# Performance work log

Measured on AMD Instinct MI355X. Metric: run time of the kernel, lower is better.

Reference implementation:

```python
"""Hybrid streaming-encoder trunk: DEPTH layers of a Griffin-style parallel-branch block.

Each layer:
  mixer sub-layer : adaLN-modulated pre-RMSNorm -> ONE combined input projection whose columns
                    are partitioned into [stick-breaking q | k | v | conv B | conv C | conv x | gate_A | gate_B]
                    branch A: stick-breaking attention (QK-norm, no softmax, no positional encoding,
                              strictly causal, 128-query blocks over the causal key prefix)
                    branch B: short gated convolution y = B * causal_dwconv3(C * x)
                    each branch projected to D_MODEL, merged by per-channel sigmoid gates,
                    then one output projection, adaLN-gated residual add
  channel sub-layer: adaLN-modulated pre-RMSNorm -> SwiGLU FFN -> adaLN-gated residual add

Inputs : x (BATCH, SEQ, D_MODEL) float32, c (BATCH, D_MODEL) float32, per-layer weights stacked on a
         leading DEPTH axis.
Output : (BATCH, SEQ, D_MODEL)
"""
import math
import jax, jax.numpy as jnp
from jax import lax
import numpy as np

D_MODEL = 1024
BATCH = 4
SEQ = 4096
DEPTH = 2

Q_BLOCK = 128
SB_HEADS = 16
SB_HEAD_DIM = D_MODEL // SB_HEADS
SB_WIDTH = SB_HEADS * SB_HEAD_DIM
CONV_WIDTH = D_MODEL
CONV_K = 3
N_BRANCH = 2
FFN_HIDDEN = -(-8 * D_MODEL // (3 * 256)) * 256
IN_WIDTH = 3 * SB_WIDTH + 3 * CONV_WIDTH + N_BRANCH * D_MODEL
EPS = 1e-6


def rmsnorm(x, g):
    xf = x.astype(jnp.float32)
    y = xf * lax.rsqrt(jnp.mean(xf * xf, axis=-1, keepdims=True) + EPS)
    return (y * g.astype(jnp.float32)).astype(x.dtype)


def stick_breaking_attention(q, k, v):
    """q, k, v: (B, S, H, Dh). Strictly causal stick-breaking attention.
    A[t,s] = sigmoid(z_ts) * prod_{s<j<t} (1 - sigmoid(z_tj)),  z = q.k / sqrt(Dh), s < t.
    Returns (B, S, H*Dh)."""
    b, s_len, h, dh = q.shape
    qh = jnp.transpose(q, (0, 2, 1, 3)).astype(jnp.float32)
    kh = jnp.transpose(k, (0, 2, 1, 3)).astype(jnp.float32)
    vh = jnp.transpose(v, (0, 2, 1, 3)).astype(jnp.float32)
    inv_sqrt = 1.0 / math.sqrt(dh)
    outs = []
    for i in range(s_len // Q_BLOCK):
        t0 = i * Q_BLOCK
        n_keys = t0 + Q_BLOCK
        qb = qh[:, :, t0:t0 + Q_BLOCK]
        kp = kh[:, :, :n_keys]
        vp = vh[:, :, :n_keys]
        z = jnp.einsum('bhqd,bhkd->bhqk', qb, kp) * inv_sqrt
        t_idx = t0 + jnp.arange(Q_BLOCK)[:, None]
        s_idx = jnp.arange(n_keys)[None, :]
        mask = s_idx < t_idx
        log_not = jnp.where(mask, jax.nn.log_sigmoid(-z), 0.0)
        excl = lax.cumsum(log_not, axis=3, reverse=True) - log_not
        log_a = jax.nn.log_sigmoid(z) + excl
        a = jnp.where(mask, jnp.exp(log_a), 0.0)
        outs.append(jnp.einsum('bhqk,bhkd->bhqd', a, vp))
    o = jnp.concatenate(outs, axis=2)
    o = jnp.transpose(o, (0, 2, 1, 3)).reshape(b, s_len, h * dh)
    return o.astype(q.dtype)


def causal_dwconv(x, w):
    """x: (B, S, C), w: (CONV_K, C). Causal (left-padded) depthwise convolution."""
    ch = x.shape[-1]
    return lax.conv_general_dilated(
        x, w[:, None, :].astype(x.dtype), window_strides=(1,),
        padding=[(CONV_K - 1, 0)], dimension_numbers=('NWC', 'WIO', 'NWC'),
        feature_group_count=ch)


def setup_inputs(seed: int = 0) -> dict:
    key = jax.random.key(seed)
    ks = jax.random.split(key, 18)
    f32 = jnp.float32

    def nrm(k, shape, fan_in):
        return jax.random.normal(k, shape, f32) * (fan_in ** -0.5)

    def gain(k, shape):
        return 1.0 + 0.02 * jax.random.normal(k, shape, f32)

    return {
        "x": jax.random.normal(ks[0], (BATCH, SEQ, D_MODEL), f32),
        "c": jax.random.normal(ks[1], (BATCH, D_MODEL), f32),
        "ada_w": nrm(ks[2], (DEPTH, D_MODEL, 6 * D_MODEL), D_MODEL),
        "ada_b": 0.02 * jax.random.normal(ks[3], (DEPTH, 6 * D_MODEL), f32),
        "ln1_g": gain(ks[4], (DEPTH, D_MODEL)),
        "w_in": nrm(ks[5], (DEPTH, D_MODEL, IN_WIDTH), D_MODEL),
        "q_norm_g": gain(ks[6], (DEPTH, SB_HEAD_DIM)),
        "k_norm_g": gain(ks[7], (DEPTH, SB_HEAD_DIM)),
        "conv_w": nrm(ks[8], (DEPTH, CONV_K, CONV_WIDTH), CONV_K),
        "w_branch_a": nrm(ks[9], (DEPTH, SB_WIDTH, D_MODEL), SB_WIDTH),
        "w_branch_b": nrm(ks[10], (DEPTH, CONV_WIDTH, D_MODEL), CONV_WIDTH),
        "w_out": nrm(ks[11], (DEPTH, D_MODEL, D_MODEL), D_MODEL),
        "ln2_g": gain(ks[12], (DEPTH, D_MODEL)),
        "w_ffn_gate": nrm(ks[13], (DEPTH, D_MODEL, FFN_HIDDEN), D_MODEL),
        "w_ffn_up": nrm(ks[14], (DEPTH, D_MODEL, FFN_HIDDEN), D_MODEL),
        "w_ffn_down": nrm(ks[15], (DEPTH, FFN_HIDDEN, D_MODEL), FFN_HIDDEN),
    }


def reference(x, c, ada_w, ada_b, ln1_g, w_in, q_norm_g, k_norm_g, conv_w,
              w_branch_a, w_branch_b, w_out, ln2_g, w_ffn_gate, w_ffn_up, w_ffn_down):
    b, s_len, d = x.shape
    split_at = np.cumsum([SB_WIDTH, SB_WIDTH, SB_WIDTH,
                          CONV_WIDTH, CONV_WIDTH, CONV_WIDTH, D_MODEL])
    c_act = jax.nn.silu(c)
    for l in range(DEPTH):
        mod = c_act @ ada_w[l] + ada_b[l]
        sh1, sc1, g1, sh2, sc2, g2 = [m[:, None, :] for m in jnp.split(mod, 6, axis=-1)]

        h = rmsnorm(x, ln1_g[l]) * (1.0 + sc1) + sh1
        p = h @ w_in[l]
        q, k, v, cb, cc, cx, ga, gb = jnp.split(p, split_at, axis=-1)
        q = rmsnorm(q.reshape(b, s_len, SB_HEADS, SB_HEAD_DIM), q_norm_g[l])
        k = rmsnorm(k.reshape(b, s_len, SB_HEADS, SB_HEAD_DIM), k_norm_g[l])
        v = v.reshape(b, s_len, SB_HEADS, SB_HEAD_DIM)
        y_a = stick_breaking_attention(q, k, v)
        y_b = cb * causal_dwconv(cc * cx, conv_w[l])
        merged = (jax.nn.sigmoid(ga) * (y_a @ w_branch_a[l])
                  + jax.nn.sigmoid(gb) * (y_b @ w_branch_b[l]))
        x = x + g1 * (merged @ w_out[l])

        h = rmsnorm(x, ln2_g[l]) * (1.0 + sc2) + sh2
        f = (jax.nn.silu(h @ w_ffn_gate[l]) * (h @ w_ffn_up[l])) @ w_ffn_down[l]
        x = x + g2 * f
    return x
```

## Files before the change

### kernel.hip

```cpp
#include <hip/hip_runtime.h>
#include <hip/hip_cooperative_groups.h>
#include <cstdio>
#include <cstdint>
namespace cg = cooperative_groups;
#ifndef PROBE_SYNCS
#define PROBE_SYNCS 0
#endif
#ifndef PROBE_DUPP0
#define PROBE_DUPP0 0
#endif
#ifndef PROBE_DUP46
#define PROBE_DUP46 0
#endif
#ifndef PROBE_DUPNORM
#define PROBE_DUPNORM 0
#endif
#ifndef PROBE_NOEXIT
#define PROBE_NOEXIT 0
#endif
#ifndef PROBE_DUPGEMM
#define PROBE_DUPGEMM 0
#endif

#define LAS __attribute__((address_space(3)))
typedef unsigned short bf16_t;
typedef short bf16x8 __attribute__((ext_vector_type(8)));
typedef short s16x4 __attribute__((ext_vector_type(4)));
typedef float f32x4 __attribute__((ext_vector_type(4)));
typedef float f32x16 __attribute__((ext_vector_type(16)));
typedef unsigned u32x4 __attribute__((ext_vector_type(4)));
typedef unsigned u32x2 __attribute__((ext_vector_type(2)));
typedef float f32x2_t __attribute__((ext_vector_type(2)));
typedef __bf16 bf16x2_t __attribute__((ext_vector_type(2)));

constexpr int D = 1024, NB = 4, SEQ = 4096, M = NB * SEQ, NH = 16, HD = 64, FF = 2816, INW = 8192, DEPTH = 2;
constexpr float EPS = 1e-6f;
constexpr float LOG2E = 1.4426950408889634f;
constexpr float C2 = 0.125f * LOG2E;
constexpr int NWAVES = 8, NTHREADS = 512;

constexpr size_t MiB = 1u << 20;
constexpr size_t WS_CTL = 0, CTL_BYTES = 256 * 1024;
constexpr size_t WS_W = 1 * MiB;
constexpr size_t W_IN = 0, W_A = 16 * MiB, W_B = 18 * MiB, W_O = 20 * MiB, W_GU = 22 * MiB, W_D = 33 * MiB, W_LAYER = 38 * MiB + 512 * 1024;
constexpr size_t WS_ACT = 78 * MiB;
constexpr size_t REG = 32 * MiB;
constexpr size_t R_H = WS_ACT, R_A = WS_ACT + REG, R_B = WS_ACT + 2 * REG, R_C = WS_ACT + 3 * REG, R_D = WS_ACT + 4 * REG, WS_END = WS_ACT + 5 * REG;
static_assert(WS_W + 2 * W_LAYER <= WS_ACT, "weights");
static_assert((size_t)M * FF * 2 <= 3 * REG, "ffn hidden fits R_A..R_C");

__device__ __forceinline__ unsigned cvt_pk(float lo, float hi) { f32x2_t v = {lo, hi}; bf16x2_t b = __builtin_convertvector(v, bf16x2_t); return __builtin_bit_cast(unsigned, b); }
__device__ __forceinline__ float bf_lo(unsigned u) { return __uint_as_float(u << 16); }
__device__ __forceinline__ float bf_hi(unsigned u) { return __uint_as_float(u & 0xffff0000u); }
__device__ __forceinline__ float shx(float v, int o, int lane) { return __int_as_float(__builtin_amdgcn_ds_bpermute((lane ^ o) << 2, __float_as_int(v))); }
__device__ __forceinline__ float wave_sum(float v, int lane) {
#pragma unroll
    for (int o = 1; o < 64; o <<= 1) v += shx(v, o, lane);
    return v;
}
__device__ __forceinline__ int lane_id_opaque() { int l; asm volatile("v_mbcnt_lo_u32_b32 %0, -1, 0\n\tv_mbcnt_hi_u32_b32 %0, -1, %0" : "=v"(l)); return l; }
__device__ __forceinline__ float fast_exp2(float x) { return __builtin_amdgcn_exp2f(x); }
__device__ __forceinline__ float fast_log2(float x) { return __builtin_amdgcn_logf(x); }
__device__ __forceinline__ float fast_rcp(float x) { return __builtin_amdgcn_rcpf(x); }
__device__ __forceinline__ float sigmoidf_(float x) { return fast_rcp(1.0f + fast_exp2(-x * LOG2E)); }

namespace pg8 {
constexpr int BM = 256, BK = 64, HALF = 128, HTB = HALF * BK * 2, STAGE_BYTES = 8 * HTB, NXCD = 8, WGM = 8;
__host__ __device__ __forceinline__ int lds_byte(int r, int c) { const int st = (r >> 4) * 2 + (c >> 5), rr = r & 15, cc = c & 31, ob = rr * 64 + cc * 2; return st * 1024 + (ob ^ (((ob >> 9) & 1) << 5)); }
__host__ __device__ __forceinline__ void stage_rc(int b, int& R, int& C) { const int st = b / 1024, sb = b % 1024, swz = sb ^ (((sb >> 9) & 1) << 5); R = (st >> 1) * 16 + swz / 64; C = (st & 1) * 32 + (swz % 64) / 2; }

struct Unit { const char* A; const char* B; int pm, pn, kind; };

struct TileOrder {
    int nM, nN, nwg;
    __device__ __forceinline__ void init(int Mr, int N) { nM = Mr / BM; nN = N / BM; nwg = nM * nN; }
    __device__ __forceinline__ void map(int wgid, int& pm, int& pn) const {
        { const int q = nwg / NXCD, r = nwg % NXCD, xcd = wgid % NXCD, off = wgid / NXCD; wgid = (xcd < r ? xcd * (q + 1) : r * (q + 1) + (xcd - r) * q) + off; }
        const int nig = WGM * nN, gid = wgid / nig, fm = gid * WGM, gsz = (nM - fm) < WGM ? (nM - fm) : WGM;
        pm = fm + ((wgid % nig) % gsz); pn = (wgid % nig) / gsz;
    }
};
struct SchedPlain {
    TileOrder T; int G, c; const char* A; const char* B; size_t tstep;
    __device__ __forceinline__ bool next(int i, Unit& u) const {
        const long L = (long)i * G + c; if (L >= T.nwg) return false;
        T.map((int)L, u.pm, u.pn); u.A = A + (size_t)u.pm * tstep; u.B = B + (size_t)u.pn * tstep; u.kind = 0; return true;
    }
};
struct SchedBranch {
    TileOrder T; int G, c; const char* ws; const char* wl; size_t tstep;
    __device__ __forceinline__ bool next(int i, Unit& u) const {
        const long L = (long)(i >> 2) * G + c; if (L >= T.nwg) return false;
        T.map((int)L, u.pm, u.pn); const int sub = i & 3; u.kind = sub;
        const size_t oa = (sub == 1) ? R_B : ((sub == 3) ? R_A : R_H);
        const size_t ob = (sub == 0) ? (W_IN + (size_t)6144 * D * 2) : (sub == 1) ? W_A : (sub == 2) ? (W_IN + (size_t)7168 * D * 2) : W_B;
        u.A = ws + oa + (size_t)u.pm * tstep; u.B = wl + ob + (size_t)u.pn * tstep; return true;
    }
};

template <class Epi, class Sched>
__device__ __forceinline__ void gemm_phase(LAS unsigned char* lds, const int K, const Sched& S, const Epi& E, const int wid) {
    const int lane = lane_id_opaque(), tid = wid * 64 + lane, wr = wid >> 2, wc = wid & 3, fr = lane & 15, fq = lane >> 4;
    const int nt = K / BK;
    unsigned voff[2];
#pragma unroll
    for (int i = 0; i < 2; ++i) { int R, C; stage_rc(tid * 16 + i * 8192, R, C); voff[i] = (unsigned)(R * K + C) * 2u; }
    const size_t kstep = (size_t)(BK * 2);
    const size_t hstep = (size_t)HALF * K * 2;
    const unsigned ldsw = (unsigned)wid * 1024u;
    const int aoff = lds_byte(wr * 64 + fr, fq * 8), boff = lds_byte(wc * 32 + fr, fq * 8);
#define PG8_SA(b, h) (((b) * 2 + (h)) * HTB)
#define PG8_SB(b, h) ((4 + (b) * 2 + (h)) * HTB)
#define PG8_STAGE(bufoff, gbase) do { _Pragma("unroll") for (int _i = 0; _i < 2; ++_i) \
        __builtin_amdgcn_global_load_lds((const unsigned*)((const char*)(gbase) + voff[_i]), (LAS unsigned*)(lds + (bufoff) + ldsw + _i * 8192), 16, 0, 0); } while (0)
#define PG8_LDA(dst, b, h) do { _Pragma("unroll") for (int m = 0; m < 4; ++m) _Pragma("unroll") for (int k = 0; k < 2; ++k) dst[m][k] = *(const LAS bf16x8*)(lds + PG8_SA(b, h) + aoff + m * 2048 + k * 1024); } while (0)
#define PG8_LDB(dst, b, h) do { _Pragma("unroll") for (int n = 0; n < 2; ++n) _Pragma("unroll") for (int k = 0; k < 2; ++k) dst[n][k] = *(const LAS bf16x8*)(lds + PG8_SB(b, h) + boff + n * 2048 + k * 1024); } while (0)
#define PG8_MMA(ai, bj, At, Bt) do { __builtin_amdgcn_s_setprio(1); _Pragma("unroll") for (int m = 0; m < 4; ++m) _Pragma("unroll") for (int n = 0; n < 2; ++n) _Pragma("unroll") for (int k = 0; k < 2; ++k) \
        acc[ai][bj][m][n] = __builtin_amdgcn_mfma_f32_16x16x32_bf16(Bt[n][k], At[m][k], acc[ai][bj][m][n], 0, 0, 0); __builtin_amdgcn_s_setprio(0); } while (0)
#define PG8_WAIT_V(n) asm volatile("s_waitcnt vmcnt(" #n ")" ::: "memory")
#define PG8_WAIT_L(n) asm volatile("s_waitcnt lgkmcnt(" #n ")" ::: "memory")
#define PG8_BAR __builtin_amdgcn_s_barrier()
#define PG8_SCHED __builtin_amdgcn_sched_barrier(0)
    Unit cur, nxt; int ui = 0;
    if (!S.next(0, cur)) return;
    f32x4 acc[2][2][4][2];
#pragma unroll
    for (int a = 0; a < 2; ++a)
// ... 41 lines not shown
        cur = nxt; cA = nA; cB = nB; ++ui;
        if (wr == 1) PG8_BAR;
    }
    PG8_WAIT_V(0);
    PG8_BAR;
#undef PG8_SA
#undef PG8_SB
#undef PG8_STAGE
#undef PG8_LDA
#undef PG8_LDB
#undef PG8_MMA
#undef PG8_WAIT_V
#undef PG8_WAIT_L
#undef PG8_BAR
#undef PG8_SCHED
}

__device__ __forceinline__ u32x4 pack8(const f32x4& a, const f32x4& b) { u32x4 w; w.x = cvt_pk(a[0], a[1]); w.y = cvt_pk(a[2], a[3]); w.z = cvt_pk(b[0], b[1]); w.w = cvt_pk(b[2], b[3]); return w; }

struct EpiRegions {
    bf16_t* base;
    __device__ __forceinline__ void operator()(const f32x4 (&acc)[2][2][4][2], const Unit& u, int wr, int wc, int fr, int fq) const {
        bf16_t* dst = base + (size_t)(u.pn >> 2) * ((size_t)M * D);
        const int col = (u.pn & 3) * 256 + wc * 64 + fq * 8, row0 = u.pm * BM + wr * 64 + fr;
#pragma unroll
        for (int ai = 0; ai < 2; ++ai)
#pragma unroll
            for (int m = 0; m < 4; ++m) { bf16_t* rp = dst + (size_t)(row0 + ai * HALF + m * 16) * D + col;
#pragma unroll
                for (int bj = 0; bj < 2; ++bj) *(u32x4*)(rp + bj * 32) = pack8(acc[ai][bj][m][0], acc[ai][bj][m][1]); }
    }
};
struct EpiQKV {
    bf16_t* q; bf16_t* k; bf16_t* vt; const float* gq; const float* gk;
    __device__ __forceinline__ void operator()(const f32x4 (&acc)[2][2][4][2], const Unit& u, int wr, int wc, int fr, int fq) const {
        const int region = u.pn >> 2, head = (u.pn & 3) * 4 + wc, row0 = u.pm * BM + wr * 64 + fr;
        if (region == 2) {
            const int b = row0 >> 12;
            bf16_t* vb = vt + ((size_t)(b * NH + head) * HD) * SEQ;
#pragma unroll
            for (int ai = 0; ai < 2; ++ai)
#pragma unroll
                for (int m = 0; m < 4; ++m) { const int s = (row0 + ai * HALF + m * 16) & (SEQ - 1);
#pragma unroll
                    for (int bj = 0; bj < 2; ++bj)
#pragma unroll
                        for (int n = 0; n < 2; ++n)
#pragma unroll
                            for (int j = 0; j < 4; ++j) { const int d = bj * 32 + fq * 8 + n * 4 + j; const unsigned w = cvt_pk(acc[ai][bj][m][n][j], 0.f);
                                vb[(size_t)d * SEQ + s] = (bf16_t)(w & 0xffffu); } }
        } else {
            const float* g = region == 0 ? gq : gk; const float sc = region == 0 ? C2 : 1.0f;
            bf16_t* dst = region == 0 ? q : k;
            f32x4 gv[2][2];
#pragma unroll
            for (int bj = 0; bj < 2; ++bj)
#pragma unroll
                for (int n = 0; n < 2; ++n) gv[bj][n] = *(const f32x4*)(g + bj * 32 + fq * 8 + n * 4) * sc;
            const int col = head * 64 + fq * 8;
#pragma unroll
            for (int ai = 0; ai < 2; ++ai)
#pragma unroll
                for (int m = 0; m < 4; ++m) {
                    float ss = 0.f;
#pragma unroll
                    for (int bj = 0; bj < 2; ++bj)
#pragma unroll
                        for (int n = 0; n < 2; ++n) { const f32x4 x = acc[ai][bj][m][n]; ss += (x[0] * x[0] + x[1] * x[1]) + (x[2] * x[2] + x[3] * x[3]); }
                    ss += shx(ss, 16, fr + 16 * fq); ss += shx(ss, 32, fr + 16 * fq);
                    const float r = 1.0f / sqrtf(ss * (1.0f / 64.0f) + EPS);
                    bf16_t* rp = dst + (size_t)(row0 + ai * HALF + m * 16) * D + col;
#pragma unroll
                    for (int bj = 0; bj < 2; ++bj) { const f32x4 a = acc[ai][bj][m][0] * r * gv[bj][0], b2 = acc[ai][bj][m][1] * r * gv[bj][1]; *(u32x4*)(rp + bj * 32) = pack8(a, b2); }
                }
        }
    }
};
struct EpiBranch {
    bf16_t* S1; bf16_t* TM;
    __device__ __forceinline__ void operator()(const f32x4 (&acc)[2][2][4][2], const Unit& u, int wr, int wc, int fr, int fq) const {
        const int col = u.pn * 256 + wc * 64 + fq * 8, row0 = u.pm * BM + wr * 64 + fr, kind = u.kind;
#pragma unroll
        for (int ai = 0; ai < 2; ++ai)
#pragma unroll
            for (int m = 0; m < 4; ++m) { const size_t off = (size_t)(row0 + ai * HALF + m * 16) * D + col;
#pragma unroll
// ... 39 lines not shown
    __device__ __forceinline__ void operator()(const f32x4 (&acc)[2][2][4][2], const Unit& u, int wr, int wc, int fr, int fq) const {
        const int col = u.pn * 128 + wc * 32 + fq * 8, row0 = u.pm * BM + wr * 64 + fr;
#pragma unroll
        for (int ai = 0; ai < 2; ++ai)
#pragma unroll
            for (int m = 0; m < 4; ++m) {
                f32x4 o[2];
#pragma unroll
                for (int n = 0; n < 2; ++n)
#pragma unroll
                    for (int j = 0; j < 4; ++j) { const float gt = acc[ai][0][m][n][j]; o[n][j] = gt * sigmoidf_(gt) * acc[ai][1][m][n][j]; }
                *(u32x4*)(f + (size_t)(row0 + ai * HALF + m * 16) * FF + col) = pack8(o[0], o[1]);
            }
    }
};
}

#define LDS_WAIT() asm volatile("s_waitcnt lgkmcnt(0)" ::: "memory")
__device__ __forceinline__ void transpose_item(const float* W, int N, int K, int n0, bf16_t* WT, int a0, int k0, LAS float* scr, int lane) {
#pragma unroll 8
    for (int i = 0; i < 32; ++i) { const int kk = 2 * i + (lane >> 5); scr[kk * 33 + (lane & 31)] = W[(size_t)(k0 + kk) * N + n0 + (lane & 31)]; }
    LDS_WAIT(); asm volatile("" ::: "memory");
    const int c = lane & 7;
#pragma unroll
    for (int j = 0; j < 4; ++j) { const int s = (lane >> 3) + 8 * j; const int lo = 8 * ((s >> 2) & 3) + 4 * (s >> 4) + (s & 3);
        const LAS float* sp = scr + (8 * c) * 33 + lo;
        u32x4 o; o.x = cvt_pk(sp[0 * 33], sp[1 * 33]); o.y = cvt_pk(sp[2 * 33], sp[3 * 33]); o.z = cvt_pk(sp[4 * 33], sp[5 * 33]); o.w = cvt_pk(sp[6 * 33], sp[7 * 33]);
        *(u32x4*)(WT + (size_t)(a0 + s) * K + k0 + 8 * c) = o; }
    LDS_WAIT(); asm volatile("" ::: "memory");
}

struct Params { const float* in[16]; float* out; unsigned char* ws; };

__device__ __forceinline__ void phase0(const Params& p, LAS unsigned char* lds, int gw, int NGW, int wave, int lane) {
    LAS float* scr = (LAS float*)(lds + wave * 16384);
    constexpr int I_IN = 256 * 16, I_SQ = 32 * 16, I_GU = 176 * 16, I_D = 32 * 44, I_LAYER = I_IN + 3 * I_SQ + I_GU + I_D;
    constexpr int I_MOD = 2 * 32 * 24;
    for (int it = gw; it < I_MOD; it += NGW) {
        const int l = it / (32 * 24), r = it % (32 * 24), kc = r / 24, nb = r % 24;
        const float* aw = p.in[2] + (size_t)l * D * 6144 + (size_t)(kc * 32) * 6144 + nb * 256 + lane * 4;
        const float* c = p.in[1];
        f32x4 a[4];
#pragma unroll
        for (int b = 0; b < 4; ++b) a[b] = (f32x4){0.f, 0.f, 0.f, 0.f};
#pragma unroll 8
        for (int k = 0; k < 32; ++k) { const f32x4 w = *(const f32x4*)(aw + (size_t)k * 6144);
#pragma unroll
            for (int b = 0; b < 4; ++b) { const float cv = c[b * D + kc * 32 + k]; const float sv = cv * sigmoidf_(cv); a[b] += w * sv; } }
        float* mp = (float*)(p.ws + R_D) + ((size_t)(l * 32 + kc) * 4) * 6144 + nb * 256 + lane * 4;
#pragma unroll
        for (int b = 0; b < 4; ++b) *(f32x4*)(mp + (size_t)b * 6144) = a[b];
    }
    for (int it = gw; it < DEPTH * I_LAYER; it += NGW) {
        const int l = it / I_LAYER; int r = it % I_LAYER;
        unsigned char* wl = p.ws + WS_W + (size_t)l * W_LAYER;
        if (r < I_IN) { const int kb = r / 256, g = r % 256; const int pn = g >> 3, bj = (g >> 2) & 1, wc = g & 3;
            transpose_item(p.in[5] + (size_t)l * D * INW, INW, D, 256 * pn + 64 * wc + 32 * bj, (bf16_t*)(wl + W_IN), 32 * g, 64 * kb, scr, lane); continue; }
        r -= I_IN;
        if (r < 3 * I_SQ) { const int which = r / I_SQ; r %= I_SQ; const int kb = r / 32, g = r % 32; const int pn = g >> 3, bj = (g >> 2) & 1, wc = g & 3;
            const float* src = p.in[9 + which] + (size_t)l * D * D; bf16_t* dst = (bf16_t*)(wl + (which == 0 ? W_A : which == 1 ? W_B : W_O));
            transpose_item(src, D, D, 256 * pn + 64 * wc + 32 * bj, dst, 32 * g, 64 * kb, scr, lane); continue; }
        r -= 3 * I_SQ;
        if (r < I_GU) { const int kb = r / 176, g = r % 176; const int pn = g >> 3, bj = (g >> 2) & 1, wc = g & 3;
            const float* src = p.in[bj ? 14 : 13] + (size_t)l * D * FF;
            transpose_item(src, FF, D, 128 * pn + 32 * wc, (bf16_t*)(wl + W_GU), 32 * g, 64 * kb, scr, lane); continue; }
        r -= I_GU;
        { const int kb = r / 32, g = r % 32; const int pn = g >> 3, bj = (g >> 2) & 1, wc = g & 3;
            transpose_item(p.in[15] + (size_t)l * FF * D, D, FF, 256 * pn + 64 * wc + 32 * bj, (bf16_t*)(wl + W_D), 32 * g, 64 * kb, scr, lane); }
    }
}

__device__ __forceinline__ void norm_phase(const float* x, const float* g, const float* modl, int sh_off, int sc_off, bf16_t* h, int gw, int NGW) {
    const int lane = lane_id_opaque();
    for (int m = gw; m < M; m += NGW) {
        const int b = m >> 12;
        const f32x4* xr = (const f32x4*)(x + (size_t)m * D) + lane;
        f32x4 v[4]; float s = 0.f;
#pragma unroll
        for (int j = 0; j < 4; ++j) { v[j] = xr[64 * j]; s += (v[j][0] * v[j][0] + v[j][1] * v[j][1]) + (v[j][2] * v[j][2] + v[j][3] * v[j][3]); }
        const float r = 1.0f / sqrtf(wave_sum(s, lane) * (1.0f / D) + EPS);
        u32x2* o8 = (u32x2*)(h + (size_t)m * D) + lane;
#pragma unroll
        for (int j = 0; j < 4; ++j) { const int col = 4 * (64 * j + lane);
            const f32x4 gg = *(const f32x4*)(g + col), sc = *(const f32x4*)(modl + b * 6144 + sc_off + col), sh = *(const f32x4*)(modl + b * 6144 + sh_off + col);
            const f32x4 y = (v[j] * r * gg) * (sc + 1.0f) + sh;
            u32x2 w; w.x = cvt_pk(y[0], y[1]); w.y = cvt_pk(y[2], y[3]); o8[64 * j] = w; }
    }
}
// ... 5 lines not shown
        float w0[8], w1[8], w2[8];
#pragma unroll
        for (int i = 0; i < 8; ++i) { w0[i] = cw[ch + i]; w1[i] = cw[D + ch + i]; w2[i] = cw[2 * D + ch + i]; }
        float um2[8], um1[8];
#pragma unroll
        for (int i = 0; i < 8; ++i) { um2[i] = 0.f; um1[i] = 0.f; }
        if ((t0 & (SEQ - 1)) != 0) {
            const u32x4 a2 = *(const u32x4*)(cc + (size_t)(t0 - 2) * D + ch), b2 = *(const u32x4*)(cx + (size_t)(t0 - 2) * D + ch);
            const u32x4 a1 = *(const u32x4*)(cc + (size_t)(t0 - 1) * D + ch), b1 = *(const u32x4*)(cx + (size_t)(t0 - 1) * D + ch);
#pragma unroll
            for (int i = 0; i < 4; ++i) { um2[2 * i] = bf_lo(a2[i]) * bf_lo(b2[i]); um2[2 * i + 1] = bf_hi(a2[i]) * bf_hi(b2[i]);
                um1[2 * i] = bf_lo(a1[i]) * bf_lo(b1[i]); um1[2 * i + 1] = bf_hi(a1[i]) * bf_hi(b1[i]); }
        }
#pragma unroll 4
        for (int t = 0; t < 16; ++t) {
            const size_t off = (size_t)(t0 + t) * D + ch;
            const u32x4 a = *(const u32x4*)(cc + off), b = *(const u32x4*)(cx + off), e = *(const u32x4*)(cb + off);
            float u[8], y[8];
#pragma unroll
            for (int i = 0; i < 4; ++i) { u[2 * i] = bf_lo(a[i]) * bf_lo(b[i]); u[2 * i + 1] = bf_hi(a[i]) * bf_hi(b[i]); }
#pragma unroll
            for (int i = 0; i < 4; ++i) {
                y[2 * i] = bf_lo(e[i]) * (w0[2 * i] * um2[2 * i] + w1[2 * i] * um1[2 * i] + w2[2 * i] * u[2 * i]);
                y[2 * i + 1] = bf_hi(e[i]) * (w0[2 * i + 1] * um2[2 * i + 1] + w1[2 * i + 1] * um1[2 * i + 1] + w2[2 * i + 1] * u[2 * i + 1]); }
            u32x4 o; o.x = cvt_pk(y[0], y[1]); o.y = cvt_pk(y[2], y[3]); o.z = cvt_pk(y[4], y[5]); o.w = cvt_pk(y[6], y[7]);
            *(u32x4*)(cb + off) = o;
#pragma unroll
            for (int i = 0; i < 8; ++i) { um2[i] = um1[i]; um1[i] = u[i]; }
        }
    }
}

#define MFMA32(a, b, c) __builtin_amdgcn_mfma_f32_32x32x16_bf16((a), (b), (c), 0, 0, 0)
constexpr float SB_EXIT = PROBE_NOEXIT ? -1.0f : 1.0e-37f;
__device__ __forceinline__ float vmin_(float a, float b) { float r; asm("v_min_f32_e32 %0, %1, %2" : "=v"(r) : "v"(a), "v"(b)); return r; }
struct AttnState { f32x16 o0, o1; float P; bf16x8 kf[4]; };
template <bool DIAG>
__device__ __forceinline__ void attn_step(AttnState& st, const bf16x8 (&qf)[4], const bf16_t* kbase, const bf16_t* vbase, int j0, bool more, int n, int hh, int lane) {
    s16x4 vf[2][2][2];
#pragma unroll
    for (int mb = 0; mb < 2; ++mb)
#pragma unroll
        for (int s = 0; s < 2; ++s)
#pragma unroll
            for (int hf = 0; hf < 2; ++hf) vf[mb][s][hf] = *(const s16x4*)(vbase + (size_t)mb * 32 * SEQ + j0 + 16 * s + 8 * hf);
    f32x16 sa;
#pragma unroll
    for (int r = 0; r < 16; ++r) sa[r] = 0.f;
#pragma unroll
    for (int kk = 0; kk < 4; ++kk) sa = MFMA32(st.kf[kk], qf[kk], sa);
    if (more) {
#pragma unroll
        for (int kk = 0; kk < 4; ++kk) st.kf[kk] = *(const bf16x8*)(kbase + (size_t)(j0 - 32) * D + kk * 16);
    }
    float om[16], be[16];
#pragma unroll
    for (int r = 0; r < 16; ++r) {
        const float e = fast_exp2(vmin_(sa[r], 80.0f));
        float o = fast_rcp(1.0f + e), b = e * o;
        if (DIAG) { const int ki = (r & 3) + 8 * (r >> 2) + 4 * hh; if (ki >= n) { o = 1.0f; b = 0.f; } }
        om[r] = o; be[r] = b;
    }
    float g[4], pg[4];
#pragma unroll
    for (int q = 0; q < 4; ++q) g[q] = (om[4 * q] * om[4 * q + 1]) * (om[4 * q + 2] * om[4 * q + 3]);
#pragma unroll
    for (int q = 0; q < 4; ++q) pg[q] = shx(g[q], 32, lane);
// ... 21 lines not shown
    bf16_t* qrow = QO + (size_t)(b * SEQ + t0 + n) * D + h * HD;
    bf16x8 qf[4];
#pragma unroll
    for (int kk = 0; kk < 4; ++kk) qf[kk] = *(const bf16x8*)(qrow + kk * 16 + hh * 8);
    AttnState st;
#pragma unroll
    for (int r = 0; r < 16; ++r) { st.o0[r] = 0.f; st.o1[r] = 0.f; }
    st.P = 1.0f;
    const bf16_t* kbase = Kp + (size_t)(b * SEQ + n) * D + h * HD + hh * 8;
    const bf16_t* vbase = VT + ((size_t)(b * NH + h) * HD + n) * SEQ + 4 * hh;
#pragma unroll
    for (int kk = 0; kk < 4; ++kk) st.kf[kk] = *(const bf16x8*)(kbase + (size_t)t0 * D + kk * 16);
    attn_step<true>(st, qf, kbase, vbase, t0, qblk > 0, n, hh, lane);
    for (int kb = qblk - 1; kb >= 0; --kb) {
        if (!__any(st.P > SB_EXIT)) break;
        attn_step<false>(st, qf, kbase, vbase, kb * 32, kb > 0, n, hh, lane);
    }
#pragma unroll
    for (int q = 0; q < 4; ++q) {
        u32x2 w0, w1; w0.x = cvt_pk(st.o0[4 * q], st.o0[4 * q + 1]); w0.y = cvt_pk(st.o0[4 * q + 2], st.o0[4 * q + 3]); w1.x = cvt_pk(st.o1[4 * q], st.o1[4 * q + 1]); w1.y = cvt_pk(st.o1[4 * q + 2], st.o1[4 * q + 3]);
        *(u32x2*)(qrow + 8 * q + 4 * hh) = w0; *(u32x2*)(qrow + 32 + 8 * q + 4 * hh) = w1;
    }
}
__device__ __forceinline__ void attn_phase(bf16_t* QO, const bf16_t* Kp, const bf16_t* VT, int gw, int NGW) {
    const int lane = lane_id_opaque();
    constexpr int NQB = SEQ / 32, NTASK = NB * NH * NQB;
    int i = 0;
    for (int tau = gw; tau < NTASK; tau += NGW, ++i) {
        const int bh = tau / NQB, qr = tau % NQB, qblk = (i & 1) ? (NQB - 1 - qr) : qr;
        attn_task(QO, Kp, VT, bh / NH, bh % NH, qblk, lane);
    }
}


#define XB_TMO      128
#define XB_XCNT(j)  (256  + 64 * (j))
#define XB_XSUB(j)  (1280 + 64 * (j))
#define XB_XGEN(j)  (2304 + 64 * (j))
#define XB_TOP      3328
#define XB_TOPGEN   3392
#define XCD_BAR_WORDS 3456
#define XB_SPIN_CAP (1u << 18)
__device__ __forceinline__ unsigned xb_ld(unsigned* p)              { return __hip_atomic_load(p, __ATOMIC_RELAXED, __HIP_MEMORY_SCOPE_AGENT); }
__device__ __forceinline__ unsigned xb_add(unsigned* p, unsigned v) { return __hip_atomic_fetch_add(p, v, __ATOMIC_RELAXED, __HIP_MEMORY_SCOPE_AGENT); }
__device__ __forceinline__ unsigned xb_xcc_id() { return (unsigned)__builtin_amdgcn_s_getreg((3 << 11) | 20) & 0xFu; }
#define XB_SPIN(cond, bar) do { unsigned _sp = 0; while (cond) { __builtin_amdgcn_s_sleep(1); \
    if ((++_sp & 255u) == 0u) { if (xb_ld(&(bar)[XB_TMO])) break; if (_sp > XB_SPIN_CAP) { atomicAdd(&(bar)[XB_TMO], 1u); break; } } } } while (0)
struct XcdBarrier { unsigned* bar; unsigned x; volatile LAS unsigned* st; };
__device__ __forceinline__ XcdBarrier xcd_barrier_post(unsigned* bar, volatile LAS unsigned* st, int tid) {
    XcdBarrier b; b.bar = bar; b.x = xb_xcc_id(); b.st = st;
    if (tid == 0) (void)xb_add(&bar[XB_XCNT(b.x)], 1u);
    return b;
}
__device__ __forceinline__ void xcd_barrier_complete(unsigned* bar, unsigned x, unsigned& nloc, unsigned& nx) {
    const unsigned G = gridDim.x * gridDim.y * gridDim.z;
    unsigned sum, cnt, mine, sp = 0u;
    for (;;) {
        sum = 0u; cnt = 0u; mine = 0u;
#pragma unroll
        for (unsigned j = 0; j < 16; ++j) { const unsigned c = xb_ld(&bar[XB_XCNT(j)]); sum += c; cnt += (c > 0u) ? 1u : 0u; mine = (j == x) ? c : mine; }
        if (sum == G) break;
        __builtin_amdgcn_s_sleep(1);
        if ((++sp & 255u) == 0u) { if (xb_ld(&bar[XB_TMO])) break; if (sp > XB_SPIN_CAP) { atomicAdd(&bar[XB_TMO], 1u); break; } }
    }
    nloc = mine > 0u ? mine : 1u; nx = cnt > 0u ? cnt : 1u;
}
// ... 8 lines not shown
        const unsigned old = xb_add(&bar[XB_XSUB(b.x)], 1u);
        const unsigned gen = old / nloc;
        if (old + 1u == (gen + 1u) * nloc) {
            __builtin_amdgcn_fence(__ATOMIC_RELEASE, "agent");
            asm volatile("s_waitcnt vmcnt(0)" ::: "memory");
            const unsigned og = xb_add(&bar[XB_TOP], 1u);
            const unsigned tg = og / nx;
            if (og + 1u == (tg + 1u) * nx) xb_add(&bar[XB_TOPGEN], 1u);
            else XB_SPIN(xb_ld(&bar[XB_TOPGEN]) == tg, bar);
            __builtin_amdgcn_fence(__ATOMIC_ACQUIRE, "agent");
            xb_add(&bar[XB_XGEN(b.x)], 1u);
            asm volatile("s_waitcnt vmcnt(0)" ::: "memory");
        } else {
            XB_SPIN(xb_ld(&bar[XB_XGEN(b.x)]) == gen, bar);
            __builtin_amdgcn_fence(__ATOMIC_ACQUIRE, "agent");
            asm volatile("s_waitcnt vmcnt(0)" ::: "memory");
        }
    }
    __syncthreads();
}

constexpr int LDS_BYTES = 131072 + 1024;
__global__ void __launch_bounds__(NTHREADS, 2) fwd_kernel(Params p) {
    extern __shared__ __attribute__((aligned(16))) unsigned char lds_raw[];
    LAS unsigned char* lds = (LAS unsigned char*)lds_raw;
    cg::grid_group grid = cg::this_grid();
#define CG_SYNC() do { asm volatile("s_waitcnt vmcnt(0)" ::: "memory"); grid.sync(); if (wave == 0) { __builtin_amdgcn_fence(__ATOMIC_ACQUIRE, "agent"); asm volatile("s_waitcnt vmcnt(0)" ::: "memory"); } __syncthreads(); } while (0)
#define GRID_SYNC() xcd_barrier(xb, leader)
    const int tid0 = threadIdx.x, wave = __builtin_amdgcn_readfirstlane(tid0 >> 6);
    const int G = gridDim.x, bx = blockIdx.x;
    const int gw = bx * NWAVES + wave, NGW = G * NWAVES, NT = G * NTHREADS;
    unsigned char* ws = p.ws;
    float* mod = (float*)(ws + WS_CTL);
    bf16_t* Rh = (bf16_t*)(ws + R_H); bf16_t* Ra = (bf16_t*)(ws + R_A); bf16_t* Rb = (bf16_t*)(ws + R_B); bf16_t* Rc = (bf16_t*)(ws + R_C); bf16_t* Rd = (bf16_t*)(ws + R_D);

    unsigned* barw = (unsigned*)(ws + WS_CTL + 200 * 1024);
    volatile LAS unsigned* bst = (volatile LAS unsigned*)(lds + 131072);
    const bool leader = (wave == 0) && (lane_id_opaque() == 0);
    if (leader) { bst[0] = 0u; bst[1] = 0u; }
    if (bx == 0) { const int t = wave * 64 + lane_id_opaque(); for (int i = t; i < XCD_BAR_WORDS; i += NTHREADS) barw[i] = 0u; }
    phase0(p, lds, gw, NGW, wave, lane_id_opaque());
    if (PROBE_DUPP0) phase0(p, lds, gw, NGW, wave, lane_id_opaque());
    CG_SYNC();
    const XcdBarrier xb = xcd_barrier_post(barw, bst, leader ? 0 : 1);
#pragma unroll 1
    for (int i = 0; i < PROBE_SYNCS; ++i) GRID_SYNC();
    {
        const int gt = bx * NTHREADS + wave * 64 + lane_id_opaque();
        for (int it = gt; it < 2 * 4 * 1536; it += NT) {
            const int l = it / 6144, r = it % 6144, b = r / 1536, n4 = r % 1536;
            f32x4 a = *(const f32x4*)(p.in[3] + l * 6144 + n4 * 4);
            const float* mp = (const float*)(ws + R_D) + ((size_t)(l * 32) * 4 + b) * 6144 + n4 * 4;
#pragma unroll 8
            for (int kc = 0; kc < 32; ++kc) a += *(const f32x4*)(mp + (size_t)kc * 4 * 6144);
            *(f32x4*)(mod + (size_t)(l * 4 + b) * 6144 + n4 * 4) = a;
        }
    }
    GRID_SYNC();

#pragma unroll 1
    for (int l = 0; l < DEPTH; ++l) {
        const float* modl = mod + (size_t)l * 4 * 6144;
        const unsigned char* wl = ws + WS_W + (size_t)l * W_LAYER;
        const float* xin = (l == 0) ? p.in[0] : p.out;
        norm_phase(xin, p.in[4] + l * D, modl, 0, 1024, Rh, gw, NGW);
        if (PROBE_DUPNORM) norm_phase(xin, p.in[4] + l * D, modl, 0, 1024, Rh, gw, NGW);
        GRID_SYNC();
        { pg8::SchedPlain S; S.T.init(M, 3072); S.G = G; S.c = bx; S.A = (const char*)Rh; S.B = (const char*)(wl + W_IN) + (size_t)3072 * D * 2; S.tstep = (size_t)256 * D * 2;
          pg8::EpiRegions E{Ra};
          pg8::gemm_phase(lds, D, S, E, wave);
          if (PROBE_DUPGEMM) pg8::gemm_phase(lds, D, S, E, wave); }
        GRID_SYNC();
        conv_phase(Ra, Rb, Rc, p.in[8] + (size_t)l * 3 * D, bx * NTHREADS + wave * 64, NT);
        GRID_SYNC();
        { pg8::SchedPlain S; S.T.init(M, 3072); S.G = G; S.c = bx; S.A = (const char*)Rh; S.B = (const char*)(wl + W_IN); S.tstep = (size_t)256 * D * 2;
          pg8::EpiQKV E{Rb, Rc, Rd, p.in[6] + l * HD, p.in[7] + l * HD};
          pg8::gemm_phase(lds, D, S, E, wave);
          if (PROBE_DUP46 & 1) pg8::gemm_phase(lds, D, S, E, wave); }
        GRID_SYNC();
        attn_phase(Rb, Rc, Rd, gw, NGW);
        GRID_SYNC();
        { pg8::SchedBranch S; S.T.init(M, D); S.G = G; S.c = bx; S.ws = (const char*)ws; S.wl = (const char*)wl; S.tstep = (size_t)256 * D * 2;
          pg8::EpiBranch E{Rd, Rc};
          pg8::gemm_phase(lds, D, S, E, wave);
          if (PROBE_DUP46 & 2) pg8::gemm_phase(lds, D, S, E, wave); }
        GRID_SYNC();
        { pg8::SchedPlain S; S.T.init(M, D); S.G = G; S.c = bx; S.A = (const char*)Rc; S.B = (const char*)(wl + W_O); S.tstep = (size_t)256 * D * 2;
          pg8::EpiResid E{xin, p.out, modl + 2048};
          pg8::gemm_phase(lds, D, S, E, wave); }
        GRID_SYNC();
        norm_phase(p.out, p.in[12] + l * D, modl, 3072, 4096, Rh, gw, NGW);
        if (PROBE_DUPNORM) norm_phase(p.out, p.in[12] + l * D, modl, 3072, 4096, Rh, gw, NGW);
        GRID_SYNC();
        { pg8::SchedPlain S; S.T.init(M, 2 * FF); S.G = G; S.c = bx; S.A = (const char*)Rh; S.B = (const char*)(wl + W_GU); S.tstep = (size_t)256 * D * 2;
          pg8::EpiGU E{Ra};
          pg8::gemm_phase(lds, D, S, E, wave);
          if (PROBE_DUPGEMM) pg8::gemm_phase(lds, D, S, E, wave); }
        GRID_SYNC();
        { pg8::SchedPlain S; S.T.init(M, D); S.G = G; S.c = bx; S.A = (const char*)Ra; S.B = (const char*)(wl + W_D); S.tstep = (size_t)256 * FF * 2;
          pg8::EpiResid E{p.out, p.out, modl + 5120};
          pg8::gemm_phase(lds, FF, S, E, wave); }
        if (l + 1 < DEPTH) GRID_SYNC();
    }
}

extern "C" void kernel_launch(void* const* d_in, const int* in_sizes, int n_in, void* d_out, int out_size, void* d_ws, size_t ws_size, hipStream_t stream) {
    static int grid_blocks = 0;
    if (grid_blocks == 0) {
        if (n_in != 16 || out_size != M * D || ws_size < WS_END) { fprintf(stderr, "kernel_launch: unexpected shapes (n_in %d out %d ws %zu need %zu)\n", n_in, out_size, ws_size, (size_t)WS_END); grid_blocks = -1; return; }
        int dev = 0, cus = 0, per_cu = 0;
        hipGetDevice(&dev);
        hipDeviceGetAttribute(&cus, hipDeviceAttributeMultiprocessorCount, dev);
        hipFuncSetAttribute((const void*)fwd_kernel, hipFuncAttributeMaxDynamicSharedMemorySize, LDS_BYTES);
        hipOccupancyMaxActiveBlocksPerMultiprocessor(&per_cu, (const void*)fwd_kernel, NTHREADS, LDS_BYTES);
        (void)hipGetLastError();
        if (per_cu < 1) { fprintf(stderr, "kernel_launch: occupancy query says %d blocks per CU\n", per_cu); per_cu = 1; }
        grid_blocks = cus;
    }
    if (grid_blocks < 0) return;
    Params p{};
    for (int i = 0; i < 16; ++i) p.in[i] = (const float*)d_in[i];
    p.out = (float*)d_out; p.ws = (unsigned char*)d_ws;
    void* args[] = {&p};
    hipError_t e = hipLaunchCooperativeKernel((const void*)fwd_kernel, dim3(grid_blocks), dim3(NTHREADS), args, LDS_BYTES, stream);
    if (e != hipSuccess) fprintf(stderr, "cooperative launch failed: %s (grid %d)\n", hipGetErrorString(e), grid_blocks);
}
```

Baseline: 1.784 ms.

## Merge input-projection GEMMs and co-schedule conv with attention in one phase

The two separate input-projection GEMMs (conv columns, then q/k/v columns) become a single 6144-wide GEMM whose epilogue writes q/k/v and the three conv regions. The conv phase now runs in the same phase as attention, with odd and even waves ordering the two differently, which removes two grid barriers per layer. Per-layer weight transposition is done just in time before each layer and combined with the next layer's norm in the same barrier interval, so only one layer's weights are kept in the workspace. The workspace layout grows to seven activation regions, and the probe macros are removed.

New measurement: 1.757 ms. About the same (-1.5%).

```diff
diff --git a/kernel.hip b/kernel.hip
--- a/kernel.hip
+++ b/kernel.hip
@@ -3,24 +3,6 @@
 #include <cstdio>
 #include <cstdint>
 namespace cg = cooperative_groups;
-#ifndef PROBE_SYNCS
-#define PROBE_SYNCS 0
-#endif
-#ifndef PROBE_DUPP0
-#define PROBE_DUPP0 0
-#endif
-#ifndef PROBE_DUP46
-#define PROBE_DUP46 0
-#endif
-#ifndef PROBE_DUPNORM
-#define PROBE_DUPNORM 0
-#endif
-#ifndef PROBE_NOEXIT
-#define PROBE_NOEXIT 0
-#endif
-#ifndef PROBE_DUPGEMM
-#define PROBE_DUPGEMM 0
-#endif
 
 #define LAS __attribute__((address_space(3)))
 typedef unsigned short bf16_t;
@@ -43,11 +25,12 @@
 constexpr size_t WS_CTL = 0, CTL_BYTES = 256 * 1024;
 constexpr size_t WS_W = 1 * MiB;
 constexpr size_t W_IN = 0, W_A = 16 * MiB, W_B = 18 * MiB, W_O = 20 * MiB, W_GU = 22 * MiB, W_D = 33 * MiB, W_LAYER = 38 * MiB + 512 * 1024;
-constexpr size_t WS_ACT = 78 * MiB;
+constexpr size_t WS_ACT = 40 * MiB;
 constexpr size_t REG = 32 * MiB;
-constexpr size_t R_H = WS_ACT, R_A = WS_ACT + REG, R_B = WS_ACT + 2 * REG, R_C = WS_ACT + 3 * REG, R_D = WS_ACT + 4 * REG, WS_END = WS_ACT + 5 * REG;
-static_assert(WS_W + 2 * W_LAYER <= WS_ACT, "weights");
-static_assert((size_t)M * FF * 2 <= 3 * REG, "ffn hidden fits R_A..R_C");
+constexpr size_t R_H = WS_ACT, R_Q = WS_ACT + REG, R_K = WS_ACT + 2 * REG, R_V = WS_ACT + 3 * REG, R_CB = WS_ACT + 4 * REG, R_CC = WS_ACT + 5 * REG, R_CX = WS_ACT + 6 * REG, WS_END = WS_ACT + 7 * REG;
+static_assert(WS_W + W_LAYER <= WS_ACT, "weights");
+static_assert((size_t)M * FF * 2 <= 3 * REG, "ffn hidden fits R_Q..R_V");
+static_assert(WS_END <= 279028736, "workspace >= sum of the inputs' bytes");
 
 __device__ __forceinline__ unsigned cvt_pk(float lo, float hi) { f32x2_t v = {lo, hi}; bf16x2_t b = __builtin_convertvector(v, bf16x2_t); return __builtin_bit_cast(unsigned, b); }
 __device__ __forceinline__ float bf_lo(unsigned u) { return __uint_as_float(u << 16); }
@@ -92,7 +75,7 @@
     __device__ __forceinline__ bool next(int i, Unit& u) const {
         const long L = (long)(i >> 2) * G + c; if (L >= T.nwg) return false;
         T.map((int)L, u.pm, u.pn); const int sub = i & 3; u.kind = sub;
-        const size_t oa = (sub == 1) ? R_B : ((sub == 3) ? R_A : R_H);
+        const size_t oa = (sub == 1) ? R_Q : ((sub == 3) ? R_CB : R_H);
         const size_t ob = (sub == 0) ? (W_IN + (size_t)6144 * D * 2) : (sub == 1) ? W_A : (sub == 2) ? (W_IN + (size_t)7168 * D * 2) : W_B;
         u.A = ws + oa + (size_t)u.pm * tstep; u.B = wl + ob + (size_t)u.pn * tstep; return true;
     }
@@ -200,12 +183,12 @@
     }
 };
 struct EpiQKV {
-    bf16_t* q; bf16_t* k; bf16_t* vt; const float* gq; const float* gk;
+    bf16_t* base; const float* gq; const float* gk;
     __device__ __forceinline__ void operator()(const f32x4 (&acc)[2][2][4][2], const Unit& u, int wr, int wc, int fr, int fq) const {
         const int region = u.pn >> 2, head = (u.pn & 3) * 4 + wc, row0 = u.pm * BM + wr * 64 + fr;
         if (region == 2) {
             const int b = row0 >> 12;
-            bf16_t* vb = vt + ((size_t)(b * NH + head) * HD) * SEQ;
+            bf16_t* vb = base + (size_t)2 * M * D + ((size_t)(b * NH + head) * HD) * SEQ;
 #pragma unroll
             for (int ai = 0; ai < 2; ++ai)
 #pragma unroll
@@ -217,9 +200,18 @@
 #pragma unroll
                             for (int j = 0; j < 4; ++j) { const int d = bj * 32 + fq * 8 + n * 4 + j; const unsigned w = cvt_pk(acc[ai][bj][m][n][j], 0.f);
                                 vb[(size_t)d * SEQ + s] = (bf16_t)(w & 0xffffu); } }
+        } else if (region >= 3) {
+            bf16_t* dst = base + (size_t)region * ((size_t)M * D);
+            const int col = (u.pn & 3) * 256 + wc * 64 + fq * 8;
+#pragma unroll
+            for (int ai = 0; ai < 2; ++ai)
+#pragma unroll
+                for (int m = 0; m < 4; ++m) { bf16_t* rp = dst + (size_t)(row0 + ai * HALF + m * 16) * D + col;
+#pragma unroll
+                    for (int bj = 0; bj < 2; ++bj) *(u32x4*)(rp + bj * 32) = pack8(acc[ai][bj][m][0], acc[ai][bj][m][1]); }
         } else {
             const float* g = region == 0 ? gq : gk; const float sc = region == 0 ? C2 : 1.0f;
-            bf16_t* dst = region == 0 ? q : k;
+            bf16_t* dst = base + (size_t)region * ((size_t)M * D);
             f32x4 gv[2][2];
 #pragma unroll
             for (int bj = 0; bj < 2; ++bj)
@@ -325,11 +317,11 @@
 
 struct Params { const float* in[16]; float* out; unsigned char* ws; };
 
-__device__ __forceinline__ void phase0(const Params& p, LAS unsigned char* lds, int gw, int NGW, int wave, int lane) {
+__device__ __forceinline__ void phase0(const Params& p, LAS unsigned char* lds, int gw, int NGW, int wave, int lane, const int l, const bool with_mod) {
     LAS float* scr = (LAS float*)(lds + wave * 16384);
     constexpr int I_IN = 256 * 16, I_SQ = 32 * 16, I_GU = 176 * 16, I_D = 32 * 44, I_LAYER = I_IN + 3 * I_SQ + I_GU + I_D;
     constexpr int I_MOD = 2 * 32 * 24;
-    for (int it = gw; it < I_MOD; it += NGW) {
+    for (int it = gw; it < (with_mod ? I_MOD : 0); it += NGW) {
         const int l = it / (32 * 24), r = it % (32 * 24), kc = r / 24, nb = r % 24;
         const float* aw = p.in[2] + (size_t)l * D * 6144 + (size_t)(kc * 32) * 6144 + nb * 256 + lane * 4;
         const float* c = p.in[1];
@@ -340,13 +332,13 @@
         for (int k = 0; k < 32; ++k) { const f32x4 w = *(const f32x4*)(aw + (size_t)k * 6144);
 #pragma unroll
             for (int b = 0; b < 4; ++b) { const float cv = c[b * D + kc * 32 + k]; const float sv = cv * sigmoidf_(cv); a[b] += w * sv; } }
-        float* mp = (float*)(p.ws + R_D) + ((size_t)(l * 32 + kc) * 4) * 6144 + nb * 256 + lane * 4;
+        float* mp = (float*)(p.ws + R_CX) + ((size_t)(l * 32 + kc) * 4) * 6144 + nb * 256 + lane * 4;
 #pragma unroll
         for (int b = 0; b < 4; ++b) *(f32x4*)(mp + (size_t)b * 6144) = a[b];
     }
-    for (int it = gw; it < DEPTH * I_LAYER; it += NGW) {
-        const int l = it / I_LAYER; int r = it % I_LAYER;
-        unsigned char* wl = p.ws + WS_W + (size_t)l * W_LAYER;
+    for (int it = gw; it < I_LAYER; it += NGW) {
+        int r = it;
+        unsigned char* wl = p.ws + WS_W;
         if (r < I_IN) { const int kb = r / 256, g = r % 256; const int pn = g >> 3, bj = (g >> 2) & 1, wc = g & 3;
             transpose_item(p.in[5] + (size_t)l * D * INW, INW, D, 256 * pn + 64 * wc + 32 * bj, (bf16_t*)(wl + W_IN), 32 * g, 64 * kb, scr, lane); continue; }
         r -= I_IN;
@@ -418,7 +410,7 @@
 }
 
 #define MFMA32(a, b, c) __builtin_amdgcn_mfma_f32_32x32x16_bf16((a), (b), (c), 0, 0, 0)
-constexpr float SB_EXIT = PROBE_NOEXIT ? -1.0f : 1.0e-37f;
+constexpr float SB_EXIT = 1.0e-37f;
 __device__ __forceinline__ float vmin_(float a, float b) { float r; asm("v_min_f32_e32 %0, %1, %2" : "=v"(r) : "v"(a), "v"(b)); return r; }
 struct AttnState { f32x16 o0, o1; float P; bf16x8 kf[4]; };
 template <bool DIAG>
@@ -506,6 +498,11 @@
     }
 }
 
+
+__device__ __forceinline__ void mixer_phase(bf16_t* QO, const bf16_t* Kp, const bf16_t* VT, bf16_t* cb, const bf16_t* cc, const bf16_t* cx, const float* cw, int gw, int NGW, int wave, int gt0, int NT) {
+    if (wave & 1) { conv_phase(cb, cc, cx, cw, gt0, NT); attn_phase(QO, Kp, VT, gw, NGW); }
+    else          { attn_phase(QO, Kp, VT, gw, NGW); conv_phase(cb, cc, cx, cw, gt0, NT); }
+}
 
 #define XB_TMO      128
 #define XB_XCNT(j)  (256  + 64 * (j))
@@ -580,75 +577,66 @@
     const int gw = bx * NWAVES + wave, NGW = G * NWAVES, NT = G * NTHREADS;
     unsigned char* ws = p.ws;
     float* mod = (float*)(ws + WS_CTL);
-    bf16_t* Rh = (bf16_t*)(ws + R_H); bf16_t* Ra = (bf16_t*)(ws + R_A); bf16_t* Rb = (bf16_t*)(ws + R_B); bf16_t* Rc = (bf16_t*)(ws + R_C); bf16_t* Rd = (bf16_t*)(ws + R_D);
+    bf16_t* Rh = (bf16_t*)(ws + R_H); bf16_t* Rq = (bf16_t*)(ws + R_Q); bf16_t* Rk = (bf16_t*)(ws + R_K); bf16_t* Rv = (bf16_t*)(ws + R_V);
+    bf16_t* Rcb = (bf16_t*)(ws + R_CB); bf16_t* Rcc = (bf16_t*)(ws + R_CC); bf16_t* Rcx = (bf16_t*)(ws + R_CX);
+    const unsigned char* wl = ws + WS_W;
 
     unsigned* barw = (unsigned*)(ws + WS_CTL + 200 * 1024);
     volatile LAS unsigned* bst = (volatile LAS unsigned*)(lds + 131072);
     const bool leader = (wave == 0) && (lane_id_opaque() == 0);
     if (leader) { bst[0] = 0u; bst[1] = 0u; }
     if (bx == 0) { const int t = wave * 64 + lane_id_opaque(); for (int i = t; i < XCD_BAR_WORDS; i += NTHREADS) barw[i] = 0u; }
-    phase0(p, lds, gw, NGW, wave, lane_id_opaque());
-    if (PROBE_DUPP0) phase0(p, lds, gw, NGW, wave, lane_id_opaque());
+    phase0(p, lds, gw, NGW, wave, lane_id_opaque(), 0, true);
     CG_SYNC();
     const XcdBarrier xb = xcd_barrier_post(barw, bst, leader ? 0 : 1);
-#pragma unroll 1
-    for (int i = 0; i < PROBE_SYNCS; ++i) GRID_SYNC();
     {
         const int gt = bx * NTHREADS + wave * 64 + lane_id_opaque();
         for (int it = gt; it < 2 * 4 * 1536; it += NT) {
             const int l = it / 6144, r = it % 6144, b = r / 1536, n4 = r % 1536;
             f32x4 a = *(const f32x4*)(p.in[3] + l * 6144 + n4 * 4);
-            const float* mp = (const float*)(ws + R_D) + ((size_t)(l * 32) * 4 + b) * 6144 + n4 * 4;
+            const float* mp = (const float*)(ws + R_CX) + ((size_t)(l * 32) * 4 + b) * 6144 + n4 * 4;
 #pragma unroll 8
             for (int kc = 0; kc < 32; ++kc) a += *(const f32x4*)(mp + (size_t)kc * 4 * 6144);
             *(f32x4*)(mod + (size_t)(l * 4 + b) * 6144 + n4 * 4) = a;
         }
     }
     GRID_SYNC();
+    norm_phase(p.in[0], p.in[4], mod, 0, 1024, Rh, gw, NGW);
+    GRID_SYNC();
 
 #pragma unroll 1
     for (int l = 0; l < DEPTH; ++l) {
         const float* modl = mod + (size_t)l * 4 * 6144;
-        const unsigned char* wl = ws + WS_W + (size_t)l * W_LAYER;
         const float* xin = (l == 0) ? p.in[0] : p.out;
-        norm_phase(xin, p.in[4] + l * D, modl, 0, 1024, Rh, gw, NGW);
-        if (PROBE_DUPNORM) norm_phase(xin, p.in[4] + l * D, modl, 0, 1024, Rh, gw, NGW);
+        { pg8::SchedPlain S; S.T.init(M, 6144); S.G = G; S.c = bx; S.A = (const char*)Rh; S.B = (const char*)(wl + W_IN); S.tstep = (size_t)256 * D * 2;
+          pg8::EpiQKV E{Rq, p.in[6] + l * HD, p.in[7] + l * HD};
+          pg8::gemm_phase(lds, D, S, E, wave); }
         GRID_SYNC();
-        { pg8::SchedPlain S; S.T.init(M, 3072); S.G = G; S.c = bx; S.A = (const char*)Rh; S.B = (const char*)(wl + W_IN) + (size_t)3072 * D * 2; S.tstep = (size_t)256 * D * 2;
-          pg8::EpiRegions E{Ra};
-          pg8::gemm_phase(lds, D, S, E, wave);
-          if (PROBE_DUPGEMM) pg8::gemm_phase(lds, D, S, E, wave); }
-        GRID_SYNC();
-        conv_phase(Ra, Rb, Rc, p.in[8] + (size_t)l * 3 * D, bx * NTHREADS + wave * 64, NT);
-        GRID_SYNC();
-        { pg8::SchedPlain S; S.T.init(M, 3072); S.G = G; S.c = bx; S.A = (const char*)Rh; S.B = (const char*)(wl + W_IN); S.tstep = (size_t)256 * D * 2;
-          pg8::EpiQKV E{Rb, Rc, Rd, p.in[6] + l * HD, p.in[7] + l * HD};
-          pg8::gemm_phase(lds, D, S, E, wave);
-          if (PROBE_DUP46 & 1) pg8::gemm_phase(lds, D, S, E, wave); }
-        GRID_SYNC();
-        attn_phase(Rb, Rc, Rd, gw, NGW);
+        mixer_phase(Rq, Rk, Rv, Rcb, Rcc, Rcx, p.in[8] + (size_t)l * 3 * D, gw, NGW, wave, bx * NTHREADS + wave * 64, NT);
         GRID_SYNC();
         { pg8::SchedBranch S; S.T.init(M, D); S.G = G; S.c = bx; S.ws = (const char*)ws; S.wl = (const char*)wl; S.tstep = (size_t)256 * D * 2;
-          pg8::EpiBranch E{Rd, Rc};
-          pg8::gemm_phase(lds, D, S, E, wave);
-          if (PROBE_DUP46 & 2) pg8::gemm_phase(lds, D, S, E, wave); }
+          pg8::EpiBranch E{Rv, Rk};
+          pg8::gemm_phase(lds, D, S, E, wave); }
         GRID_SYNC();
-        { pg8::SchedPlain S; S.T.init(M, D); S.G = G; S.c = bx; S.A = (const char*)Rc; S.B = (const char*)(wl + W_O); S.tstep = (size_t)256 * D * 2;
+        { pg8::SchedPlain S; S.T.init(M, D); S.G = G; S.c = bx; S.A = (const char*)Rk; S.B = (const char*)(wl + W_O); S.tstep = (size_t)256 * D * 2;
           pg8::EpiResid E{xin, p.out, modl + 2048};
           pg8::gemm_phase(lds, D, S, E, wave); }
         GRID_SYNC();
         norm_phase(p.out, p.in[12] + l * D, modl, 3072, 4096, Rh, gw, NGW);
-        if (PROBE_DUPNORM) norm_phase(p.out, p.in[12] + l * D, modl, 3072, 4096, Rh, gw, NGW);
         GRID_SYNC();
         { pg8::SchedPlain S; S.T.init(M, 2 * FF); S.G = G; S.c = bx; S.A = (const char*)Rh; S.B = (const char*)(wl + W_GU); S.tstep = (size_t)256 * D * 2;
-          pg8::EpiGU E{Ra};
-          pg8::gemm_phase(lds, D, S, E, wave);
-          if (PROBE_DUPGEMM) pg8::gemm_phase(lds, D, S, E, wave); }
+          pg8::EpiGU E{Rq};
+          pg8::gemm_phase(lds, D, S, E, wave); }
         GRID_SYNC();
-        { pg8::SchedPlain S; S.T.init(M, D); S.G = G; S.c = bx; S.A = (const char*)Ra; S.B = (const char*)(wl + W_D); S.tstep = (size_t)256 * FF * 2;
+        { pg8::SchedPlain S; S.T.init(M, D); S.G = G; S.c = bx; S.A = (const char*)Rq; S.B = (const char*)(wl + W_D); S.tstep = (size_t)256 * FF * 2;
           pg8::EpiResid E{p.out, p.out, modl + 5120};
           pg8::gemm_phase(lds, FF, S, E, wave); }
-        if (l + 1 < DEPTH) GRID_SYNC();
+        if (l + 1 < DEPTH) {
+            GRID_SYNC();
+            phase0(p, lds, gw, NGW, wave, lane_id_opaque(), l + 1, false);
+            norm_phase(p.out, p.in[4] + (l + 1) * D, mod + (size_t)(l + 1) * 4 * 6144, 0, 1024, Rh, gw, NGW);
+            GRID_SYNC();
+        }
     }
 }
 
```
